# Optimization experiments

Hardware: AMD Instinct MI355X
Metric: run time of the kernel (lower is better)

## Reference

```python
import jax, jax.numpy as jnp
from jax import lax

D_MODEL = 1024
BATCH = 8
SEQ = 2048
DEPTH = 2
DEC_BATCH = 32
DEC_SEQ = 64
PAST_LEN = 2048

CHUNK = 64
N_MIXERS = 2
N_GLA_LAYERS = (DEPTH + 1) // 2
N_FOX_LAYERS = DEPTH // 2

GLA_HEADS = 4
GLA_DK = D_MODEL // 2 // GLA_HEADS
GLA_DV = D_MODEL // GLA_HEADS
GLA_HK = GLA_HEADS * GLA_DK
GLA_HV = GLA_HEADS * GLA_DV
GLA_GATE_RANK = 16
GLA_GATE_TAU = 16.0
GLA_IN = 2 * GLA_HK + 2 * GLA_HV + GLA_GATE_RANK

FOX_HEADS = 16
FOX_HD = D_MODEL // FOX_HEADS
FOX_HW = FOX_HEADS * FOX_HD
FOX_IN = 3 * FOX_HW + FOX_HEADS
FOX_QBLOCK = 128
FOX_FORGET_BIAS_INIT = 3.0

D_FF = -(-8 * D_MODEL // (3 * 256)) * 256
EPS = 1e-6
MASK_VALUE = -1e30


def rmsnorm(x, g):
    xf = x.astype(jnp.float32)
    y = xf * lax.rsqrt(jnp.mean(xf * xf, axis=-1, keepdims=True) + EPS)
    return (y * g.astype(jnp.float32)).astype(x.dtype)


def swiglu(h, w_in, w_down):
    gu = h @ w_in
    gate, up = jnp.split(gu, [D_FF], axis=-1)
    return (jax.nn.silu(gate) * up) @ w_down


def gla_recurrence(q, k, v, g, s0):
    B, T = q.shape[:2]
    n = -(-T // CHUNK)
    pad = n * CHUNK - T

    def pad_t(a):
        return jnp.pad(a, ((0, 0), (0, pad), (0, 0), (0, 0)))

    def to_blocks(a):
        return a.reshape(B, n, CHUNK, a.shape[2], a.shape[3]).transpose(1, 0, 3, 2, 4)

    qc = to_blocks(pad_t(q)).astype(jnp.float32)
    kc = to_blocks(pad_t(k)).astype(jnp.float32)
    vc = to_blocks(pad_t(v)).astype(jnp.float32)
    gc = to_blocks(pad_t(g)).astype(jnp.float32)
    b = jnp.cumsum(gc, axis=3)
    b_last = b[:, :, :, -1:, :]
    qe = qc * jnp.exp(b) * (GLA_DK ** -0.5)
    ke = kc * jnp.exp(-b)
    kd = kc * jnp.exp(b_last - b)
    causal = jnp.tril(jnp.ones((CHUNK, CHUNK), dtype=bool))
    a = jnp.where(causal, jnp.einsum('nbhtd,nbhsd->nbhts', qe, ke), 0.0)
    o_intra = jnp.einsum('nbhts,nbhsv->nbhtv', a, vc)

    def step(s, xs):
        qe_c, kd_c, v_c, dec_c = xs
        o = jnp.einsum('bhtd,bhdv->bhtv', qe_c, s)
        s = s * dec_c[..., None] + jnp.einsum('bhsd,bhsv->bhdv', kd_c, v_c)
        return s, o

    s_fin, o_inter = lax.scan(step, s0.astype(jnp.float32),
                              (qe, kd, vc, jnp.exp(b_last[:, :, :, 0, :])))
    o = (o_intra + o_inter).transpose(1, 0, 3, 2, 4).reshape(B, n * CHUNK, GLA_HEADS, GLA_DV)[:, :T]
    return o.astype(q.dtype), s_fin.astype(s0.dtype)


def gla_mixer(h, s0, w_in, w_g2, b_g, norm_g, w_out):
    B, T, _ = h.shape
    proj = h @ w_in
    q, k, v, r, gl = jnp.split(proj, [GLA_HK, 2 * GLA_HK, 2 * GLA_HK + GLA_HV, 2 * GLA_HK + 2 * GLA_HV], axis=-1)
    q = q.reshape(B, T, GLA_HEADS, GLA_DK)
    k = k.reshape(B, T, GLA_HEADS, GLA_DK)
    v = v.reshape(B, T, GLA_HEADS, GLA_DV)
    g = (jax.nn.log_sigmoid((gl @ w_g2 + b_g).astype(jnp.float32)) / GLA_GATE_TAU)
    g = g.reshape(B, T, GLA_HEADS, GLA_DK)
    o, s = gla_recurrence(q, k, v, g, s0)
    o = rmsnorm(o, norm_g.reshape(GLA_HEADS, GLA_DV)).reshape(B, T, GLA_HV)
    return (o * jax.nn.silu(r)) @ w_out, s


def fox_attend(q, k, v, c_q, c_k, q_pos, k_pos):
    s = jnp.einsum('bqhd,bkhd->bhqk', q, k).astype(jnp.float32) * (FOX_HD ** -0.5)
    bias = c_q.transpose(0, 2, 1)[:, :, :, None] - c_k.transpose(0, 2, 1)[:, :, None, :]
    mask = k_pos[None, :] <= q_pos[:, None]
    p = jax.nn.softmax(jnp.where(mask, s + bias, MASK_VALUE), axis=-1)
    return jnp.einsum('bhqk,bkhd->bqhd', p.astype(v.dtype), v)


def fox_project(h, w_in, b_f):
    B, T, _ = h.shape
    proj = h @ w_in
    q, k, v, fl = jnp.split(proj, [FOX_HW, 2 * FOX_HW, 3 * FOX_HW], axis=-1)
    q = q.reshape(B, T, FOX_HEADS, FOX_HD)
    k = k.reshape(B, T, FOX_HEADS, FOX_HD)
    v = v.reshape(B, T, FOX_HEADS, FOX_HD)
    logf = jax.nn.log_sigmoid((fl + b_f).astype(jnp.float32))
    return q, k, v, logf


def fox_mixer_prompt(h, w_in, b_f, w_out):
    B, T, _ = h.shape
    q, k, v, logf = fox_project(h, w_in, b_f)
    c = jnp.cumsum(logf, axis=1)
    nb = T // FOX_QBLOCK
    qb = q.reshape(B, nb, FOX_QBLOCK, FOX_HEADS, FOX_HD).transpose(1, 0, 2, 3, 4)
    cb = c.reshape(B, nb, FOX_QBLOCK, FOX_HEADS).transpose(1, 0, 2, 3)
    pos = jnp.arange(T, dtype=jnp.int32)
    pb = pos.reshape(nb, FOX_QBLOCK)
    o = lax.map(lambda xs: fox_attend(xs[0], k, v, xs[1], c, xs[2], pos), (qb, cb, pb))
    o = o.transpose(1, 0, 2, 3, 4).reshape(B, T, FOX_HW)
    return o @ w_out, k, v, logf.astype(h.dtype)


def fox_mixer_sample(h, k_cache, v_cache, logf_cache, w_in, b_f, w_out):
    B, S, _ = h.shape
    P = k_cache.shape[1]
    q, k, v, logf = fox_project(h, w_in, b_f)
    k_all = jnp.concatenate([k_cache.astype(k.dtype), k], axis=1)
    v_all = jnp.concatenate([v_cache.astype(v.dtype), v], axis=1)
    c = jnp.cumsum(jnp.concatenate([logf_cache.astype(jnp.float32), logf], axis=1), axis=1)
    k_pos = jnp.arange(P + S, dtype=jnp.int32)
    q_pos = P + jnp.arange(S, dtype=jnp.int32)
    o = fox_attend(q, k_all, v_all, c[:, P:], c, q_pos, k_pos).reshape(B, S, FOX_HW)
    return o @ w_out, k, v, logf.astype(h.dtype)


def setup_inputs(seed: int = 0) -> dict:
    key = jax.random.key(seed)
    ks = jax.random.split(key, 24)
    nrm = lambda k, shape, scale: jax.random.normal(k, shape, jnp.float32) * scale
    return {
        "x_prompt": nrm(ks[0], (BATCH, SEQ, D_MODEL), 1.0),
        "x_sample": nrm(ks[1], (DEC_BATCH, DEC_SEQ, D_MODEL), 1.0),
        "state_gla": nrm(ks[2], (N_GLA_LAYERS, DEC_BATCH, GLA_HEADS, GLA_DK, GLA_DV), 0.5),
        "cache_fox_k": nrm(ks[3], (N_FOX_LAYERS, DEC_BATCH, PAST_LEN, FOX_HEADS, FOX_HD), 1.0),
        "cache_fox_v": nrm(ks[4], (N_FOX_LAYERS, DEC_BATCH, PAST_LEN, FOX_HEADS, FOX_HD), 1.0),
        "cache_fox_logf": jax.nn.log_sigmoid(FOX_FORGET_BIAS_INIT + nrm(ks[5], (N_FOX_LAYERS, DEC_BATCH, PAST_LEN, FOX_HEADS), 1.0)),
        "norm_mix": 1.0 + nrm(ks[6], (DEPTH, D_MODEL), 0.02),
        "gla_w_in": nrm(ks[7], (N_GLA_LAYERS, D_MODEL, GLA_IN), D_MODEL ** -0.5),
        "gla_w_g2": nrm(ks[8], (N_GLA_LAYERS, GLA_GATE_RANK, GLA_HK), GLA_GATE_RANK ** -0.5),
        "gla_b_g": nrm(ks[9], (N_GLA_LAYERS, GLA_HK), 0.1),
        "gla_norm": 1.0 + nrm(ks[10], (N_GLA_LAYERS, GLA_HV), 0.02),
        "gla_w_out": nrm(ks[11], (N_GLA_LAYERS, GLA_HV, D_MODEL), GLA_HV ** -0.5),
        "fox_w_in": nrm(ks[12], (N_FOX_LAYERS, D_MODEL, FOX_IN), D_MODEL ** -0.5),
        "fox_b_f": FOX_FORGET_BIAS_INIT + nrm(ks[13], (N_FOX_LAYERS, FOX_HEADS), 0.1),
        "fox_w_out": nrm(ks[14], (N_FOX_LAYERS, FOX_HW, D_MODEL), FOX_HW ** -0.5),
        "norm_ffn": 1.0 + nrm(ks[15], (DEPTH, D_MODEL), 0.02),
        "ffn_w_in": nrm(ks[16], (DEPTH, D_MODEL, 2 * D_FF), D_MODEL ** -0.5),
        "ffn_w_down": nrm(ks[17], (DEPTH, D_FF, D_MODEL), D_FF ** -0.5),
        "norm_final": 1.0 + nrm(ks[18], (D_MODEL,), 0.02),
    }


def reference(x_prompt, x_sample, state_gla, cache_fox_k, cache_fox_v, cache_fox_logf,
              norm_mix, gla_w_in, gla_w_g2, gla_b_g, gla_norm, gla_w_out,
              fox_w_in, fox_b_f, fox_w_out, norm_ffn, ffn_w_in, ffn_w_down, norm_final):
    xp, xs = x_prompt, x_sample
    gla_sp, gla_ss = [], []
    fox_kp, fox_vp, fox_fp, fox_ks, fox_vs, fox_fs = [], [], [], [], [], []
    for i in range(DEPTH):
        j = i // N_MIXERS
        hp = rmsnorm(xp, norm_mix[i])
        hs = rmsnorm(xs, norm_mix[i])
        if i % N_MIXERS == 0:
            s0 = jnp.zeros((xp.shape[0], GLA_HEADS, GLA_DK, GLA_DV), xp.dtype)
            op, sp = gla_mixer(hp, s0, gla_w_in[j], gla_w_g2[j], gla_b_g[j], gla_norm[j], gla_w_out[j])
            os_, ss = gla_mixer(hs, state_gla[j], gla_w_in[j], gla_w_g2[j], gla_b_g[j], gla_norm[j], gla_w_out[j])
            gla_sp.append(sp)
            gla_ss.append(ss)
        else:
            op, kp, vp, fp = fox_mixer_prompt(hp, fox_w_in[j], fox_b_f[j], fox_w_out[j])
            os_, ks_, vs_, fs_ = fox_mixer_sample(hs, cache_fox_k[j], cache_fox_v[j], cache_fox_logf[j],
                                                 fox_w_in[j], fox_b_f[j], fox_w_out[j])
            fox_kp.append(kp); fox_vp.append(vp); fox_fp.append(fp)
            fox_ks.append(ks_); fox_vs.append(vs_); fox_fs.append(fs_)
        xp = xp + op
        xs = xs + os_
        xp = xp + swiglu(rmsnorm(xp, norm_ffn[i]), ffn_w_in[i], ffn_w_down[i])
        xs = xs + swiglu(rmsnorm(xs, norm_ffn[i]), ffn_w_in[i], ffn_w_down[i])
    y_prompt = rmsnorm(xp, norm_final)
    y_sample = rmsnorm(xs, norm_final)
    gla_state_p = jnp.stack(gla_sp, axis=0)
    gla_state_s = jnp.stack(gla_ss, axis=0)
    fox_k_p = jnp.stack(fox_kp, axis=0)
    fox_v_p = jnp.stack(fox_vp, axis=0)
    fox_logf_p = jnp.stack(fox_fp, axis=0)
    fox_k_s = jnp.stack(fox_ks, axis=0)
    fox_v_s = jnp.stack(fox_vs, axis=0)
    fox_logf_s = jnp.stack(fox_fs, axis=0)
    return (y_prompt, y_sample, gla_state_p, fox_k_p, fox_v_p, fox_logf_p,
            gla_state_s, fox_k_s, fox_v_s, fox_logf_s)
```

## Files before the change

### kernel.hip

```cpp
#include <hip/hip_runtime.h>
#include <hip/hip_cooperative_groups.h>
#include <cstdio>
#include <cstdint>
#include <cmath>
namespace cg = cooperative_groups;
#define MK_MULTI 0
namespace pg8 {
#define PG8_LAS __attribute__((address_space(3)))
typedef unsigned short bf16_t;
typedef short bf16x8 __attribute__((ext_vector_type(8)));
typedef float f32x4 __attribute__((ext_vector_type(4)));
typedef unsigned u32x4 __attribute__((ext_vector_type(4)));
constexpr int BM = 256, BK = 64, HALF = 128, HTB = HALF * BK * 2  , STAGE_BYTES = 8 * HTB, NXCD = 8, WGM = 8;

__host__ __device__ __forceinline__ int lds_byte(int r, int c) { const int st = (r >> 4) * 2 + (c >> 5), rr = r & 15, cc = c & 31, ob = rr * 64 + cc * 2; return st * 1024 + (ob ^ (((ob >> 9) & 1) << 5)); }
__host__ __device__ __forceinline__ void stage_rc(int b, int& R, int& C) { const int st = b / 1024, sb = b % 1024, swz = sb ^ (((sb >> 9) & 1) << 5); R = (st >> 1) * 16 + swz / 64; C = (st & 1) * 32 + (swz % 64) / 2; }
__host__ __device__ __forceinline__ int perm32(int rho) { const int n = rho >> 4, i = rho & 15; return 8 * (i >> 2) + 4 * n + (i & 3); }

struct Unit { int pm, pn; };
struct Gemm { const bf16_t* A; const bf16_t* Bt; int M, N, K; };

struct StaticOrder {
    int nM, nN, nwg, G, c;
    __host__ __device__ void init(int M, int N, int G_, int c_) { nM = M / BM; nN = N / BM; nwg = nM * nN; G = G_; c = c_; }
// ... 314 lines not shown
    for (int j = 0; j < 4; ++j) gv[j] = ((const f32x4*)g)[lane + 64 * j];
    for (int m0 = gw; m0 < MT; m0 += 3 * NGW) {
        f32x4 v[3][4]; float rs[3];
#pragma unroll
        for (int q = 0; q < 3; ++q) { const int m = m0 + q * NGW; if (m < MT) { rs[q] = rsqrtf(ss[m] * (1.f / DM) + EPS);
#pragma unroll
            for (int j = 0; j < 4; ++j) v[q][j] = ((const f32x4*)(XR + (size_t)m * DM))[lane + 64 * j]; } }
#pragma unroll
        for (int q = 0; q < 3; ++q) { const int m = m0 + q * NGW; if (m < MT) {
#pragma unroll
            for (int j = 0; j < 4; ++j) ((f32x4*)(a.out + O_Y + (size_t)m * DM))[lane + 64 * j] = v[q][j] * rs[q] * gv[j]; } }
    }
}

struct EpiGlaProj {
    static constexpr bool PERM = true, AFTER_DRAIN = false;
    const float* ss; bf16_t* proj; float* gl;
    __device__ __forceinline__ void operator()(const pg8::f32x4 (&acc)[2][2][4][2], const pg8::Unit& u, int wr, int wc, int fr, int fq) const {
        const int row0 = u.pm * 256 + wr * 64 + fr;
#pragma unroll
        for (int ai = 0; ai < 2; ++ai)
#pragma unroll
            for (int m = 0; m < 4; ++m) {
                const int row = row0 + ai * 128 + m * 16; const float rs = rsqrtf(ss[row] * (1.f / DM) + EPS);
                if (u.pn < 12) {
#pragma unroll
                    for (int bj = 0; bj < 2; ++bj) { const f32x4 v0 = acc[ai][bj][m][0] * rs, v1 = acc[ai][bj][m][1] * rs;
                        u32x4 w; w.x = pk(v0[0], v0[1]); w.y = pk(v0[2], v0[3]); w.z = pk(v1[0], v1[1]); w.w = pk(v1[2], v1[3]);
                        *(u32x4*)(proj + (size_t)row * NPJ + u.pn * 256 + bj * 128 + wc * 32 + 8 * fq) = w; }
                } else if (wc == 0 && fq < 2) {
#pragma unroll
                    for (int n = 0; n < 2; ++n) *(f32x4*)(gl + (size_t)row * 16 + 8 * fq + 4 * n) = acc[ai][0][m][n] * rs;
                }
            }
    }
};
struct EpiResid {
    static constexpr bool PERM = true, AFTER_DRAIN = false;
    const float* xin_p; const float* xin_s; float* xout; bf16_t* xb; float* ssout;
    __device__ __forceinline__ void operator()(const pg8::f32x4 (&acc)[2][2][4][2], const pg8::Unit& u, int wr, int wc, int fr, int fq) const {
        const int row0 = u.pm * 256 + wr * 64 + fr;
#pragma unroll
        for (int ai = 0; ai < 2; ++ai)
#pragma unroll
            for (int m = 0; m < 4; ++m) {
                const int row = row0 + ai * 128 + m * 16;
                const float* xi = (row < MP) ? xin_p + (size_t)row * DM : xin_s + (size_t)(row - MP) * DM;
                float sq = 0.f;
#pragma unroll
                for (int bj = 0; bj < 2; ++bj) { const int col = u.pn * 256 + bj * 128 + wc * 32 + 8 * fq;
                    const f32x4 a0 = *(const f32x4*)(xi + col) + acc[ai][bj][m][0], a1 = *(const f32x4*)(xi + col + 4) + acc[ai][bj][m][1];
                    *(f32x4*)(xout + (size_t)row * DM + col) = a0; *(f32x4*)(xout + (size_t)row * DM + col + 4) = a1;
                    u32x4 w; w.x = pk(a0[0], a0[1]); w.y = pk(a0[2], a0[3]); w.z = pk(a1[0], a1[1]); w.w = pk(a1[2], a1[3]);
                    *(u32x4*)(xb + (size_t)row * DM + col) = w;
                    sq += dot4(a0) + dot4(a1); }
                sq += __shfl_xor(sq, 16); sq += __shfl_xor(sq, 32);
                if (fq == 0) atomicAdd(ssout + row, sq);
            }
    }
};
struct EpiSwiglu {
    static constexpr bool PERM = true, AFTER_DRAIN = false;
    const float* ss; bf16_t* act;
    __device__ __forceinline__ void operator()(const pg8::f32x4 (&acc)[2][2][4][2], const pg8::Unit& u, int wr, int wc, int fr, int fq) const {
        const int row0 = u.pm * 256 + wr * 64 + fr;
#pragma unroll
        for (int ai = 0; ai < 2; ++ai)
#pragma unroll
            for (int m = 0; m < 4; ++m) {
                const int row = row0 + ai * 128 + m * 16; const float rs = rsqrtf(ss[row] * (1.f / DM) + EPS);
                float y[8];
#pragma unroll
                for (int n = 0; n < 2; ++n)
#pragma unroll
                    for (int i = 0; i < 4; ++i) { const float g = acc[ai][0][m][n][i] * rs, up = acc[ai][1][m][n][i] * rs; y[4 * n + i] = g * up * __builtin_amdgcn_rcpf(1.f + __expf(-g)); }
                u32x4 w; w.x = pk(y[0], y[1]); w.y = pk(y[2], y[3]); w.z = pk(y[4], y[5]); w.w = pk(y[6], y[7]);
                *(u32x4*)(act + (size_t)row * DFF + u.pn * 128 + wc * 32 + 8 * fq) = w;
            }
    }
};
struct EpiFoxProj {
    static constexpr bool PERM = true, AFTER_DRAIN = false;
    const float* ss; bf16_t* qkv; float* out; const float* bf;
    __device__ __forceinline__ void operator()(const pg8::f32x4 (&acc)[2][2][4][2], const pg8::Unit& u, int wr, int wc, int fr, int fq) const {
        const int row0 = u.pm * 256 + wr * 64 + fr;
        const int sect = u.pn >> 2;
#pragma unroll
        for (int ai = 0; ai < 2; ++ai)
#pragma unroll
            for (int m = 0; m < 4; ++m) {
                const int row = row0 + ai * 128 + m * 16; const float rs = rsqrtf(ss[row] * (1.f / DM) + EPS);
                if (u.pn < 12) {
                    const float sc = (sect == 0) ? rs * QSCALE2 : rs;
                    float* fdst = nullptr;
                    if (sect == 1) fdst = (row < MP) ? out + O_FKP + (size_t)row * DM : out + O_FKS + (size_t)(row - MP) * DM;
                    if (sect == 2) fdst = (row < MP) ? out + O_FVP + (size_t)row * DM : out + O_FVS + (size_t)(row - MP) * DM;
#pragma unroll
                    for (int bj = 0; bj < 2; ++bj) { const f32x4 v0 = acc[ai][bj][m][0] * sc, v1 = acc[ai][bj][m][1] * sc;
                        u32x4 w; w.x = pk(v0[0], v0[1]); w.y = pk(v0[2], v0[3]); w.z = pk(v1[0], v1[1]); w.w = pk(v1[2], v1[3]);
                        const int cl = bj * 128 + wc * 32 + 8 * fq;
                        *(u32x4*)(qkv + (size_t)row * NPJ + u.pn * 256 + cl) = w;
                        if (sect > 0) { float* d = fdst + (u.pn & 3) * 256 + cl; *(f32x4*)d = v0; *(f32x4*)(d + 4) = v1; } }
                } else if (wc == 0 && fq < 2) {
                    float* d = (row < MP) ? out + O_FLP + (size_t)row * 16 : out + O_FLS + (size_t)(row - MP) * 16;
#pragma unroll
                    for (int n = 0; n < 2; ++n) { const f32x4 v = acc[ai][0][m][n] * rs; f32x4 o;
#pragma unroll
                        for (int i = 0; i < 4; ++i) o[i] = log_sigmoid(v[i] + bf[8 * fq + 4 * n + i]);
                        *(f32x4*)(d + 8 * fq + 4 * n) = o; }
                }
            }
    }
};

constexpr int GL_OFF = 0, GSUM_OFF = 4096, DECS_OFF = 6144, QE_OFF = 8192, KE_OFF = 25600, VT_OFF = 43008, AL_OFF = 79872, KDT_OFF = 8192, OL_OFF = 8192;
constexpr int QES = 136, VTS = 72, OLS = 260;

template <int MODE> __device__ __forceinline__ void gla_item(const Args& a, LAS unsigned char* lds, int cid, int h) {
    const int tid = threadIdx.x, lane = tid & 63, w = tid >> 6, l31 = lane & 31, hi = lane >> 5;
    const int row0 = cid * 64;
    const bool prompt = cid < 256;
    LAS float* GLs = (LAS float*)(lds + GL_OFF); LAS float* GSUM = (LAS float*)(lds + GSUM_OFF); LAS float* DECS = (LAS float*)(lds + DECS_OFF);
    LAS bf16_t* QE = (LAS bf16_t*)(lds + QE_OFF); LAS bf16_t* KE = (LAS bf16_t*)(lds + KE_OFF); LAS bf16_t* VT = (LAS bf16_t*)(lds + VT_OFF);
    LAS bf16_t* AL = (LAS bf16_t*)(lds + AL_OFF); LAS bf16_t* KDT = (LAS bf16_t*)(lds + KDT_OFF);
    const bf16_t* P = (const bf16_t*)(a.ws + WS_PROJ) + (size_t)row0 * NPJ;
    const float* GL = (const float*)(a.ws + WS_GL);
    const float* state = a.in[I_STATE];

    bf16x8 sfr[8];
    if (MODE == 1) {
        if (prompt) {
            const bf16_t* sp = (const bf16_t*)(a.ws + WS_SPREV) + ((size_t)(cid * 4 + h) * 256 + 32 * w + l31) * 128 + 8 * hi;
#pragma unroll
            for (int ks = 0; ks < 8; ++ks) sfr[ks] = *(const bf16x8*)(sp + 16 * ks);
        } else {
            const float* s0 = state + ((size_t)((cid - 256) * 4 + h) * 128) * 256 + 32 * w + l31;
#pragma unroll
            for (int ks = 0; ks < 8; ++ks) { float f[8];
#pragma unroll
                for (int j = 0; j < 8; ++j) f[j] = s0[(size_t)(16 * ks + 8 * hi + j) * 256];
                u32x4 o; o.x = pk(f[0], f[1]); o.y = pk(f[2], f[3]); o.z = pk(f[4], f[5]); o.w = pk(f[6], f[7]); sfr[ks] = __builtin_bit_cast(bf16x8, o); }
        }
    }
    unsigned kraw[16], qraw[16];
    {
        const int dk_ = tid & 127, tg_ = tid >> 7;
        const bf16_t* kp_ = P + (size_t)(16 * tg_) * NPJ + 512 + h * 128 + dk_;
#pragma unroll
        for (int i = 0; i < 16; ++i) kraw[i] = kp_[(size_t)i * NPJ];
        if (MODE == 1) { const bf16_t* qp_ = P + (size_t)(16 * tg_) * NPJ + h * 128 + dk_;
#pragma unroll
            for (int i = 0; i < 16; ++i) qraw[i] = qp_[(size_t)i * NPJ]; }
    }
    if (tid < 256) ((LAS f32x4*)GLs)[tid] = *(const f32x4*)(GL + (size_t)(row0 + (tid >> 2)) * 16 + (tid & 3) * 4);
    {
        const int dvv = tid & 255, th = tid >> 8; const bf16_t* vp = P + (size_t)(32 * th) * NPJ + 1024 + h * 256 + dvv;
#pragma unroll
        for (int q4 = 0; q4 < 4; ++q4) { unsigned e[8];
#pragma unroll
            for (int i = 0; i < 8; ++i) e[i] = vp[(size_t)(8 * q4 + i) * NPJ];
            u32x4 o; o.x = e[0] | (e[1] << 16); o.y = e[2] | (e[3] << 16); o.z = e[4] | (e[5] << 16); o.w = e[6] | (e[7] << 16);
            *(LAS u32x4*)(VT + dvv * VTS + 32 * th + 8 * q4) = o; }
    }
    __syncthreads();
    const int dk = tid & 127, tg = tid >> 7;
    float bc[16];
    {
        float wv[16];
#pragma unroll
        for (int j = 0; j < 16; ++j) wv[j] = a.in[I_GWG2][j * 512 + h * 128 + dk];
        const float bias = a.in[I_GBG][h * 128 + dk];
        float run = 0.f;
#pragma unroll
        for (int i = 0; i < 16; ++i) { const LAS f32x4* gp = (const LAS f32x4*)(GLs + (16 * tg + i) * 16); float z = bias;
#pragma unroll
            for (int j4 = 0; j4 < 4; ++j4) { const f32x4 gq = gp[j4]; z += gq[0] * wv[4 * j4] + gq[1] * wv[4 * j4 + 1] + gq[2] * wv[4 * j4 + 2] + gq[3] * wv[4 * j4 + 3]; }
            run += log_sigmoid(z) * (1.f / 16.f); bc[i] = run; }
        GSUM[tg * 128 + dk] = run;
    }
    __syncthreads();
    float off = 0.f, blast = 0.f;
#pragma unroll
    for (int g = 0; g < 4; ++g) { const float s = GSUM[g * 128 + dk]; blast += s; if (g < tg) off += s; }
    if (MODE == 0) {
        float kd[16];
#pragma unroll
        for (int i = 0; i < 16; ++i) { const float b = bc[i] + off; kd[i] = bf2f(kraw[i]) * __expf(blast - b); }
        u32x4 o0, o1; o0.x = pk(kd[0], kd[1]); o0.y = pk(kd[2], kd[3]); o0.z = pk(kd[4], kd[5]); o0.w = pk(kd[6], kd[7]);
        o1.x = pk(kd[8], kd[9]); o1.y = pk(kd[10], kd[11]); o1.z = pk(kd[12], kd[13]); o1.w = pk(kd[14], kd[15]);
        *(LAS u32x4*)(KDT + dk * VTS + 16 * tg) = o0; *(LAS u32x4*)(KDT + dk * VTS + 16 * tg + 8) = o1;
        if (tg == 0) { const float d = __expf(blast); DECS[dk] = d; if (prompt) ((float*)(a.ws + WS_DEC))[(size_t)(cid * 4 + h) * 128 + dk] = d; }
    } else {
#pragma unroll
        for (int i = 0; i < 16; ++i) { const float b = bc[i] + off; const int t = 16 * tg + i;
            const float qe = bf2f(qraw[i]) * __expf(b) * 0.08838834764831845f, ke = bf2f(kraw[i]) * __expf(-b);
            QE[t * QES + dk] = (bf16_t)f2bf(qe); KE[t * QES + dk] = (bf16_t)f2bf(ke); }
    }
    __syncthreads();
    if (MODE == 0) {
        bf16x8 vf[4];
#pragma unroll
        for (int ks = 0; ks < 4; ++ks) vf[ks] = *(const LAS bf16x8*)(VT + (32 * w + l31) * VTS + 16 * ks + 8 * hi);
        f32x16 acc[4];
#pragma unroll
        for (int d = 0; d < 4; ++d) acc[d] = f32x16{};
#pragma unroll
        for (int d = 0; d < 4; ++d)
#pragma unroll
            for (int ks = 0; ks < 4; ++ks) { const bf16x8 kf = *(const LAS bf16x8*)(KDT + (32 * d + l31) * VTS + 16 * ks + 8 * hi);
                acc[d] = prompt ? MFMA32(vf[ks], kf, acc[d]) : MFMA32(kf, vf[ks], acc[d]); }
        if (prompt) {
            float* dst = (float*)(a.ws + WS_DST) + ((size_t)(cid * 4 + h) * 256 + 32 * w) * 128;
#pragma unroll
            for (int d = 0; d < 4; ++d)
#pragma unroll
                for (int r = 0; r < 16; ++r) dst[(size_t)crow(r, hi) * 128 + 32 * d + l31] = acc[d][r];
        } else {
            const size_t base = ((size_t)((cid - 256) * 4 + h) * 128) * 256;
            float* outs = a.out + O_GSS;
#pragma unroll
            for (int d = 0; d < 4; ++d)
#pragma unroll
                for (int r = 0; r < 16; ++r) { const int dkk = 32 * d + crow(r, hi); const size_t idx = base + (size_t)dkk * 256 + 32 * w + l31; outs[idx] = state[idx] * DECS[dkk] + acc[d][r]; }
        }
    } else {
        u32x2 rraw[8];
#pragma unroll
        for (int i = 0; i < 8; ++i) rraw[i] = *(const u32x2*)(P + (size_t)(8 * w + i) * NPJ + 2048 + h * 256 + 4 * lane);
        f32x16 o[2]; o[0] = f32x16{}; o[1] = f32x16{};
#pragma unroll
        for (int tb = 0; tb < 2; ++tb)
#pragma unroll
            for (int ks = 0; ks < 8; ++ks) { const bf16x8 qa = *(const LAS bf16x8*)(QE + (32 * tb + l31) * QES + 16 * ks + 8 * hi); o[tb] = MFMA32(qa, sfr[ks], o[tb]); }
        if (w < 3) {
            const int tb = (w > 0) ? 1 : 0, sb = (w == 2) ? 1 : 0;
            f32x16 am = f32x16{};
#pragma unroll
            for (int ks = 0; ks < 8; ++ks) { const bf16x8 qa = *(const LAS bf16x8*)(QE + (32 * tb + l31) * QES + 16 * ks + 8 * hi), kb = *(const LAS bf16x8*)(KE + (32 * sb + l31) * QES + 16 * ks + 8 * hi);
                am = MFMA32(qa, kb, am); }
#pragma unroll
            for (int r = 0; r < 16; ++r) { const int tl = crow(r, hi); float v = am[r]; if (tb == sb && l31 > tl) v = 0.f; AL[(32 * tb + tl) * VTS + 32 * sb + l31] = (bf16_t)f2bf(v); }
        }
        __syncthreads();
#pragma unroll
        for (int tb = 0; tb < 2; ++tb)
#pragma unroll
            for (int ks = 0; ks < 4; ++ks) { if (tb == 0 && ks >= 2) continue;
                const bf16x8 aa = *(const LAS bf16x8*)(AL + (32 * tb + l31) * VTS + 16 * ks + 8 * hi), vb = *(const LAS bf16x8*)(VT + (32 * w + l31) * VTS + 16 * ks + 8 * hi);
                o[tb] = MFMA32(aa, vb, o[tb]); }
        __syncthreads();
        LAS float* OL = (LAS float*)(lds + OL_OFF);
#pragma unroll
        for (int tb = 0; tb < 2; ++tb)
#pragma unroll
            for (int r = 0; r < 16; ++r) OL[(32 * tb + crow(r, hi)) * OLS + 32 * w + l31] = o[tb][r];
        __syncthreads();
        const f32x4 ng = *(const f32x4*)(a.in[I_GNORM] + h * 256 + 4 * lane);
        bf16_t* OG = (bf16_t*)(a.ws + WS_OG);
#pragma unroll
        for (int i = 0; i < 8; ++i) { const int t = 8 * w + i; const f32x4 v = *(const LAS f32x4*)(OL + t * OLS + 4 * lane);
            const float rs = rsqrtf(wave_sum(dot4(v)) * (1.f / 256.f) + EPS);
            const u32x2 rr = rraw[i];
            float rv[4] = {bf2f(rr.x & 0xffffu), bf2f(rr.x >> 16), bf2f(rr.y & 0xffffu), bf2f(rr.y >> 16)}; float y[4];
#pragma unroll
            for (int j = 0; j < 4; ++j) y[j] = v[j] * rs * ng[j] * rv[j] * __builtin_amdgcn_rcpf(1.f + __expf(-rv[j]));
            u32x2 ov; ov.x = pk(y[0], y[1]); ov.y = pk(y[2], y[3]);
            *(u32x2*)(OG + (size_t)(row0 + t) * DM + h * 256 + 4 * lane) = ov; }
    }
    __syncthreads();
}

__device__ __forceinline__ void gla_scan(const Args& a, int vcu, int G) {
    const int gt = vcu * 512 + threadIdx.x, NT_ = G * 512;
    const float* DST = (const float*)(a.ws + WS_DST); const float* DEC = (const float*)(a.ws + WS_DEC); bf16_t* SP = (bf16_t*)(a.ws + WS_SPREV);
    for (int it = gt; it < 32 * 8192; it += NT_) {
        const int bh = it >> 13, e4 = it & 8191, dv = e4 >> 5, dk4 = (e4 & 31) * 4, b = bh >> 2, h = bh & 3;
        f32x4 S = (f32x4){0.f, 0.f, 0.f, 0.f};
#pragma unroll 8
        for (int c = 0; c < 32; ++c) {
            const size_t ch = (size_t)((b * 32 + c) * 4 + h); const size_t base = (ch * 256 + dv) * 128 + dk4;
            const f32x4 ds = *(const f32x4*)(DST + base), de = *(const f32x4*)(DEC + ch * 128 + dk4);
            u32x2 o; o.x = pk(S[0], S[1]); o.y = pk(S[2], S[3]); *(u32x2*)(SP + base) = o;
            S = S * de + ds;
        }
        float* og = a.out + O_GSP + ((size_t)bh * 128 + dk4) * 256 + dv;
#pragma unroll
        for (int i = 0; i < 4; ++i) og[(size_t)i * 256] = S[i];
    }
}

template <int L, int C> __device__ __forceinline__ void cumsum_item(const float* src0, const float* src1, float* dst, LAS float* SEG, int hh, int seg) {
    float s = 0.f;
#pragma unroll 1
    for (int c0 = 0; c0 < L; c0 += C) { float v[C];
#pragma unroll
        for (int i = 0; i < C; ++i) { const int t = seg * L + c0 + i; v[i] = (t < 2048) ? src0[(unsigned)(t * 16 + hh)] : src1[(unsigned)((t - 2048) * 16 + hh)]; }
#pragma unroll
        for (int i = 0; i < C; ++i) s += v[i]; }
    SEG[seg * 16 + hh] = s;
    __syncthreads();
    float run = 0.f;
    for (int g = 0; g < seg; ++g) run += SEG[g * 16 + hh];
#pragma unroll 1
    for (int c0 = 0; c0 < L; c0 += C) { float v[C];
#pragma unroll
        for (int i = 0; i < C; ++i) { const int t = seg * L + c0 + i; v[i] = (t < 2048) ? src0[(unsigned)(t * 16 + hh)] : src1[(unsigned)((t - 2048) * 16 + hh)]; }
#pragma unroll
        for (int i = 0; i < C; ++i) { run += v[i]; dst[seg * L + c0 + i] = run; } }
    __syncthreads();
}
__device__ __forceinline__ void fox_cumsum(const Args& a, LAS unsigned char* lds, int vcu, int G) {
    const int tid = threadIdx.x, hh = tid & 15, seg = tid >> 4;
    LAS float* SEG = (LAS float*)lds;
    for (int it = vcu; it < 40; it += G) {
        const bool prompt = it < 8; const int b = prompt ? it : it - 8;
        const float* src0 = prompt ? a.out + O_FLP + (size_t)b * 2048 * 16 : a.in[I_CLF] + (size_t)b * 2048 * 16;
        const float* src1 = a.out + O_FLS + (size_t)b * 64 * 16;
        if (prompt) cumsum_item<64, 32>(src0, src1, (float*)(a.ws + WS_CP) + (size_t)(b * 16 + hh) * 2048, SEG, hh, seg);
        else cumsum_item<66, 22>(src0, src1, (float*)(a.ws + WS_CS) + (size_t)(b * 16 + hh) * 2112, SEG, hh, seg);
    }
}

constexpr int AT_KS = 72, AT_VS = 68, AT_BUF = 18432, AT_VOFF = 9216, AT_COFF = 17920;
struct TileRegs { u32x4 k0, k1, v0, v1; float ck; };

template <bool SAMPLE> __device__ __forceinline__ void attn_load(TileRegs& R, const Args& a, int b, int h, int t, const float* cbase, int tid) {
    const int kvl = tid >> 3, ch = tid & 7, kp = tid >> 4, c4 = tid & 15;
    if (SAMPLE && t < 32) {
        const float* kptr = a.in[I_CK] + (((size_t)b * 2048 + 64 * t + kvl) * 16 + h) * 64 + 8 * ch;
        R.k0 = *(const u32x4*)kptr; R.k1 = *(const u32x4*)(kptr + 4);
        const float* vptr = a.in[I_CV] + (((size_t)b * 2048 + 64 * t + 2 * kp) * 16 + h) * 64 + 4 * c4;
        R.v0 = *(const u32x4*)vptr; R.v1 = *(const u32x4*)(vptr + 1024);
    } else {
        const size_t rowbase = SAMPLE ? (size_t)(MP + b * 64) : (size_t)(b * 2048 + 64 * t);
        const bf16_t* qkv = (const bf16_t*)(a.ws + WS_PROJ);
        R.k0 = *(const u32x4*)(qkv + (rowbase + kvl) * NPJ + 1024 + h * 64 + 8 * ch);
        const bf16_t* vptr = qkv + (rowbase + 2 * kp) * NPJ + 2048 + h * 64 + 4 * c4;
        const u32x2 x0 = *(const u32x2*)vptr, x1 = *(const u32x2*)(vptr + NPJ);
        R.v0.x = x0.x; R.v0.y = x0.y; R.v1.x = x1.x; R.v1.y = x1.y;
    }
    if (tid < 64) R.ck = cbase[64 * t + tid] * LOG2E;
}
__device__ __forceinline__ void attn_store(const TileRegs& R, LAS unsigned char* buf, bool f32src, int tid) {
    const int kvl = tid >> 3, ch = tid & 7, kp = tid >> 4, c4 = tid & 15;
    LAS unsigned* VT32 = (LAS unsigned*)(buf + AT_VOFF);
    if (f32src) {
        u32x4 o; o.x = pk(__uint_as_float(R.k0.x), __uint_as_float(R.k0.y)); o.y = pk(__uint_as_float(R.k0.z), __uint_as_float(R.k0.w));
        o.z = pk(__uint_as_float(R.k1.x), __uint_as_float(R.k1.y)); o.w = pk(__uint_as_float(R.k1.z), __uint_as_float(R.k1.w));
        *(LAS u32x4*)(buf + (kvl * AT_KS + 8 * ch) * 2) = o;
#pragma unroll
        for (int i = 0; i < 4; ++i) VT32[(4 * c4 + i) * (AT_VS / 2) + kp] = pk(__uint_as_float(R.v0[i]), __uint_as_float(R.v1[i]));
    } else {
        *(LAS u32x4*)(buf + (kvl * AT_KS + 8 * ch) * 2) = R.k0;
        VT32[(4 * c4 + 0) * (AT_VS / 2) + kp] = (R.v0.x & 0xffffu) | (R.v1.x << 16);
        VT32[(4 * c4 + 1) * (AT_VS / 2) + kp] = (R.v0.x >> 16) | (R.v1.x & 0xffff0000u);
        VT32[(4 * c4 + 2) * (AT_VS / 2) + kp] = (R.v0.y & 0xffffu) | (R.v1.y << 16);
        VT32[(4 * c4 + 3) * (AT_VS / 2) + kp] = (R.v0.y >> 16) | (R.v1.y & 0xffff0000u);
    }
    if (tid < 64) { const float c = -R.ck; const unsigned h1 = f2bf(c); const float r1 = c - bf2f(h1); const unsigned h2 = f2bf(r1); const unsigned h3 = f2bf(r1 - bf2f(h2));
        u32x2 o; o.x = h1 | (h2 << 16); o.y = h3; ((LAS u32x2*)(buf + AT_COFF))[tid] = o; }
}

template <bool QLDS> __device__ __forceinline__ void attn_tile(const LAS unsigned char* buf, const bf16x8 (&qf)[4], const LAS bf16x8* qlds, float cq2, int qpos, int kv0, bool diag, float& mrun, float& lrun, f32x16 (&ot)[2], int l31, int hi) {
    const LAS bf16_t* Ks = (const LAS bf16_t*)buf; const LAS bf16_t* VTs = (const LAS bf16_t*)(buf + AT_VOFF); const LAS u32x2* CKs = (const LAS u32x2*)(buf + AT_COFF);
    f32x16 p0, p1;
#pragma unroll
    for (int r = 0; r < 16; ++r) { p0[r] = cq2; p1[r] = cq2; }
    {
        const u32x2 b0 = CKs[l31], b1 = CKs[32 + l31];
        const unsigned msk = hi ? 0u : 0xffffffffu;
        u32x4 x0; x0.x = b0.x & msk; x0.y = b0.y & msk; x0.z = 0u; x0.w = 0u;
        u32x4 x1; x1.x = b1.x & msk; x1.y = b1.y & msk; x1.z = 0u; x1.w = 0u;
        u32x4 qx; qx.x = 0x3F803F80u & msk; qx.y = 0x00003F80u & msk; qx.z = 0u; qx.w = 0u;
        p0 = MFMA32(__builtin_bit_cast(bf16x8, x0), __builtin_bit_cast(bf16x8, qx), p0); p1 = MFMA32(__builtin_bit_cast(bf16x8, x1), __builtin_bit_cast(bf16x8, qx), p1);
    }
#pragma unroll
    for (int ks = 0; ks < 4; ++ks) { const bf16x8 k0 = *(const LAS bf16x8*)(Ks + l31 * AT_KS + 16 * ks + 8 * hi), k1 = *(const LAS bf16x8*)(Ks + (32 + l31) * AT_KS + 16 * ks + 8 * hi);
        const bf16x8 qq = QLDS ? qlds[ks * 64] : qf[ks];
        p0 = MFMA32(k0, qq, p0); p1 = MFMA32(k1, qq, p1); }
    __builtin_amdgcn_sched_barrier(0);
    if (diag) {
        int qp = qpos - kv0; asm volatile("" : "+v"(qp));
#pragma unroll
        for (int r = 0; r < 16; ++r) { const int kv = crow(r, hi); if (kv > qp) p0[r] = -INFINITY; if (kv + 32 > qp) p1[r] = -INFINITY; }
    }
    float rm = fmaxf(p0[0], p1[0]);
#pragma unroll
    for (int r = 1; r < 16; ++r) rm = fmaxf(rm, fmaxf(p0[r], p1[r]));
    rm = fmaxf(rm, __shfl_xor(rm, 32));
    if (__all(rm < mrun - 40.f)) return;
    const float mn = fmaxf(mrun, rm);
    if (__any(mn > mrun)) {
        const float alpha = __builtin_amdgcn_exp2f(mrun - mn);
        lrun *= alpha;
#pragma unroll
        for (int r = 0; r < 16; ++r) { ot[0][r] *= alpha; ot[1][r] *= alpha; }
        mrun = mn;
    }
    float rs = 0.f;
#pragma unroll
    for (int r = 0; r < 16; ++r) { p0[r] = __builtin_amdgcn_exp2f(p0[r] - mrun); p1[r] = __builtin_amdgcn_exp2f(p1[r] - mrun); rs += p0[r] + p1[r]; }
    lrun += rs;
    bf16x8 pf[4];
    { u32x4 x; x.x = pk(p0[0], p0[1]); x.y = pk(p0[2], p0[3]); x.z = pk(p0[4], p0[5]); x.w = pk(p0[6], p0[7]); pf[0] = __builtin_bit_cast(bf16x8, x);
      x.x = pk(p0[8], p0[9]); x.y = pk(p0[10], p0[11]); x.z = pk(p0[12], p0[13]); x.w = pk(p0[14], p0[15]); pf[1] = __builtin_bit_cast(bf16x8, x);
      x.x = pk(p1[0], p1[1]); x.y = pk(p1[2], p1[3]); x.z = pk(p1[4], p1[5]); x.w = pk(p1[6], p1[7]); pf[2] = __builtin_bit_cast(bf16x8, x);
      x.x = pk(p1[8], p1[9]); x.y = pk(p1[10], p1[11]); x.z = pk(p1[12], p1[13]); x.w = pk(p1[14], p1[15]); pf[3] = __builtin_bit_cast(bf16x8, x); }
    __builtin_amdgcn_sched_barrier(0);
#pragma unroll
    for (int db = 0; db < 2; ++db)
#pragma unroll
        for (int ks = 0; ks < 4; ++ks) { const LAS bf16_t* vp = VTs + (32 * db + l31) * AT_VS + 16 * ks + 4 * hi;
            const u32x2 lo = *(const LAS u32x2*)vp, hh2 = *(const LAS u32x2*)(vp + 8);
            u32x4 x; x.x = lo.x; x.y = lo.y; x.z = hh2.x; x.w = hh2.y;
            ot[db] = MFMA32(__builtin_bit_cast(bf16x8, x), pf[ks], ot[db]); }
}

__device__ __forceinline__ void attn_unit_prompt(const Args& a, LAS unsigned char* lds, int b, int h, int qb) {
    int tid_ = threadIdx.x; asm volatile("" : "+v"(tid_));
    const int tid = tid_, lane = tid & 63, w = __builtin_amdgcn_readfirstlane(tid >> 6), l31 = lane & 31, hi = lane >> 5;
    const int NT = 4 * (qb + 1);
    const int qpos = 256 * qb + 32 * w + l31;
    const size_t qrow = (size_t)(b * 2048 + qpos);
    const float* cbase = (const float*)(a.ws + WS_CP) + (size_t)(b * 16 + h) * 2048;
    const bf16_t* qkv = (const bf16_t*)(a.ws + WS_PROJ);
    bf16x8 qf[4];
#pragma unroll
    for (int ks = 0; ks < 4; ++ks) qf[ks] = *(const bf16x8*)(qkv + qrow * NPJ + h * 64 + 16 * ks + 8 * hi);
    const float cq2 = cbase[qpos] * LOG2E;
    const int qmax_w = 256 * qb + 32 * w + 31;
    TileRegs R0, R1, R2;
    attn_load<false>(R0, a, b, h, NT - 1, cbase, tid); attn_load<false>(R1, a, b, h, NT - 2, cbase, tid); attn_load<false>(R2, a, b, h, NT - 3, cbase, tid);
    attn_store(R0, lds, false, tid);
    attn_load<false>(R0, a, b, h, NT - 4, cbase, tid);
    __syncthreads();
    float mrun = -INFINITY, lrun = 0.f;
    f32x16 ot[2]; ot[0] = f32x16{}; ot[1] = f32x16{};
#define PSTEP(tt, RR) do { if ((tt) < NT) { const int ti_ = NT - 1 - (tt); if (64 * ti_ <= qmax_w) attn_tile<false>(lds + ((tt) & 1) * AT_BUF, qf, nullptr, cq2, qpos, 64 * ti_, ti_ >= 4 * qb, mrun, lrun, ot, l31, hi); \
        if ((tt) + 1 < NT) { attn_store(RR, lds + (((tt) + 1) & 1) * AT_BUF, false, tid); if ((tt) + 4 < NT) attn_load<false>(RR, a, b, h, NT - 5 - (tt), cbase, tid); } \
        __syncthreads(); } } while (0)
// ... 176 lines not shown
```

Before: 1.820 ms.

## Store GLA chunk state deltas in bf16 and process two scan items per thread

The per-chunk GLA state contributions written to workspace are now stored as bf16 instead of fp32, which halves the bytes written by the chunk kernel and read by the inter-chunk scan. The scan loop now handles two independent items per thread, interleaving their loads to raise memory-level parallelism. The gate weight loads are hoisted earlier so their latency overlaps the other global loads. Rounding the state deltas to bf16 before the sequential accumulation adds numerical error to the carried state.

```diff
diff --git a/kernel.hip b/kernel.hip
--- a/kernel.hip
+++ b/kernel.hip
@@ -490,6 +490,10 @@
 #pragma unroll
             for (int i = 0; i < 16; ++i) qraw[i] = qp_[(size_t)i * NPJ]; }
     }
+    float wv[16];
+#pragma unroll
+    for (int j = 0; j < 16; ++j) wv[j] = a.in[I_GWG2][j * 512 + h * 128 + (tid & 127)];
+    const float bias = a.in[I_GBG][h * 128 + (tid & 127)];
     if (tid < 256) ((LAS f32x4*)GLs)[tid] = *(const f32x4*)(GL + (size_t)(row0 + (tid >> 2)) * 16 + (tid & 3) * 4);
     {
         const int dvv = tid & 255, th = tid >> 8; const bf16_t* vp = P + (size_t)(32 * th) * NPJ + 1024 + h * 256 + dvv;
@@ -504,10 +508,6 @@
     const int dk = tid & 127, tg = tid >> 7;
     float bc[16];
     {
-        float wv[16];
-#pragma unroll
-        for (int j = 0; j < 16; ++j) wv[j] = a.in[I_GWG2][j * 512 + h * 128 + dk];
-        const float bias = a.in[I_GBG][h * 128 + dk];
         float run = 0.f;
 #pragma unroll
         for (int i = 0; i < 16; ++i) { const LAS f32x4* gp = (const LAS f32x4*)(GLs + (16 * tg + i) * 16); float z = bias;
@@ -548,11 +548,11 @@
             for (int ks = 0; ks < 4; ++ks) { const bf16x8 kf = *(const LAS bf16x8*)(KDT + (32 * d + l31) * VTS + 16 * ks + 8 * hi);
                 acc[d] = prompt ? MFMA32(vf[ks], kf, acc[d]) : MFMA32(kf, vf[ks], acc[d]); }
         if (prompt) {
-            float* dst = (float*)(a.ws + WS_DST) + ((size_t)(cid * 4 + h) * 256 + 32 * w) * 128;
+            bf16_t* dst = (bf16_t*)(a.ws + WS_DST) + ((size_t)(cid * 4 + h) * 256 + 32 * w) * 128;
 #pragma unroll
             for (int d = 0; d < 4; ++d)
 #pragma unroll
-                for (int r = 0; r < 16; ++r) dst[(size_t)crow(r, hi) * 128 + 32 * d + l31] = acc[d][r];
+                for (int r = 0; r < 16; ++r) dst[(size_t)crow(r, hi) * 128 + 32 * d + l31] = (bf16_t)f2bf(acc[d][r]);
         } else {
             const size_t base = ((size_t)((cid - 256) * 4 + h) * 128) * 256;
             float* outs = a.out + O_GSS;
@@ -610,20 +610,30 @@
 
 __device__ __forceinline__ void gla_scan(const Args& a, int vcu, int G) {
     const int gt = vcu * 512 + threadIdx.x, NT_ = G * 512;
-    const float* DST = (const float*)(a.ws + WS_DST); const float* DEC = (const float*)(a.ws + WS_DEC); bf16_t* SP = (bf16_t*)(a.ws + WS_SPREV);
-    for (int it = gt; it < 32 * 8192; it += NT_) {
-        const int bh = it >> 13, e4 = it & 8191, dv = e4 >> 5, dk4 = (e4 & 31) * 4, b = bh >> 2, h = bh & 3;
-        f32x4 S = (f32x4){0.f, 0.f, 0.f, 0.f};
+    const bf16_t* DST = (const bf16_t*)(a.ws + WS_DST); const float* DEC = (const float*)(a.ws + WS_DEC); bf16_t* SP = (bf16_t*)(a.ws + WS_SPREV);
+    for (int it0 = gt; it0 < 32 * 8192; it0 += 2 * NT_) {
+        const int it1 = it0 + NT_; const bool two = it1 < 32 * 8192;
+        const int bhA = it0 >> 13, eA = it0 & 8191, dvA = eA >> 5, dkA = (eA & 31) * 4;
+        const int itB = two ? it1 : it0; const int bhB = itB >> 13, eB = itB & 8191, dvB = eB >> 5, dkB = (eB & 31) * 4;
+        f32x4 SA = (f32x4){0.f, 0.f, 0.f, 0.f}, SB = SA;
 #pragma unroll 8
         for (int c = 0; c < 32; ++c) {
-            const size_t ch = (size_t)((b * 32 + c) * 4 + h); const size_t base = (ch * 256 + dv) * 128 + dk4;
-            const f32x4 ds = *(const f32x4*)(DST + base), de = *(const f32x4*)(DEC + ch * 128 + dk4);
-            u32x2 o; o.x = pk(S[0], S[1]); o.y = pk(S[2], S[3]); *(u32x2*)(SP + base) = o;
-            S = S * de + ds;
+            const size_t chA = (size_t)(((bhA >> 2) * 32 + c) * 4 + (bhA & 3)), chB = (size_t)(((bhB >> 2) * 32 + c) * 4 + (bhB & 3));
+            const size_t baseA = (chA * 256 + dvA) * 128 + dkA, baseB = (chB * 256 + dvB) * 128 + dkB;
+            const u32x2 rA = *(const u32x2*)(DST + baseA), rB = *(const u32x2*)(DST + baseB);
+            const f32x4 deA = *(const f32x4*)(DEC + chA * 128 + dkA), deB = *(const f32x4*)(DEC + chB * 128 + dkB);
+            const f32x4 dsA = (f32x4){bf2f(rA.x & 0xffffu), bf2f(rA.x >> 16), bf2f(rA.y & 0xffffu), bf2f(rA.y >> 16)};
+            const f32x4 dsB = (f32x4){bf2f(rB.x & 0xffffu), bf2f(rB.x >> 16), bf2f(rB.y & 0xffffu), bf2f(rB.y >> 16)};
+            u32x2 o; o.x = pk(SA[0], SA[1]); o.y = pk(SA[2], SA[3]); *(u32x2*)(SP + baseA) = o;
+            if (two) { o.x = pk(SB[0], SB[1]); o.y = pk(SB[2], SB[3]); *(u32x2*)(SP + baseB) = o; }
+            SA = SA * deA + dsA; SB = SB * deB + dsB;
         }
-        float* og = a.out + O_GSP + ((size_t)bh * 128 + dk4) * 256 + dv;
-#pragma unroll
-        for (int i = 0; i < 4; ++i) og[(size_t)i * 256] = S[i];
+        float* ogA = a.out + O_GSP + ((size_t)bhA * 128 + dkA) * 256 + dvA;
+#pragma unroll
+        for (int i = 0; i < 4; ++i) ogA[(size_t)i * 256] = SA[i];
+        if (two) { float* ogB = a.out + O_GSP + ((size_t)bhB * 128 + dkB) * 256 + dvB;
+#pragma unroll
+            for (int i = 0; i < 4; ++i) ogB[(size_t)i * 256] = SB[i]; }
     }
 }
 
```

Measured after the change: 1.791 ms. No clear change (-1.6%).
